# Optimization experiments

Hardware: AMD Instinct MI355X
Metric: run time of the kernel (lower is better)

Reference implementation:

```python
"""Hybrid diffusion / flow-matching backbone layer (Hymba-style parallel head groups).

One trunk layer (DEPTH layers in general) over latent tokens with a context prefix
sharing the same layer weights. The mixing width is split into two head groups fed by
ONE combined input projection and merged by concatenation into ONE output projection:
  group A: multi-head latent attention (low-rank compressed q and kv, decoupled
           rotary key using 2-D axial rotary positions on the latent grid),
  group B: FNet Fourier mixing (real part of a 2-D DFT over positions x group channels)
           followed by a linear map.
Each group output is multiplied by a SiLU gate path of its own width (Mamba-block style).
adaLN modulation (shift, scale, gate) from SiLU(c) for latents and SiLU(c_ctx) for context;
post-normalisation with DeepNorm residual scaling.

Inputs:  x (BATCH, SEQ, D_MODEL), c (BATCH, D_MODEL), ctx (BATCH, CTX_LEN, D_MODEL),
         c_ctx (D_MODEL,), per-layer weights stacked over a leading DEPTH axis.
Output:  latent stream (BATCH, SEQ, D_MODEL).
"""
import math
import jax, jax.numpy as jnp
from jax import lax
import numpy as np

D_MODEL = 1024
BATCH = 16
SEQ = 4096
DEPTH = 1

CTX_LEN = 256
GRID_W = 64
MLA_HEADS = 8
NOPE_DIM = 64
ROPE_DIM = 32
V_DIM = 64
QK_DIM = NOPE_DIM + ROPE_DIM
Q_LORA = 256
KV_LORA = 128
MLA_WIDTH = MLA_HEADS * V_DIM
F_GROUPS = 4
F_GROUP_DIM = 128
F_WIDTH = F_GROUPS * F_GROUP_DIM
D_MIX = MLA_WIDTH + F_WIDTH
IN_SPLITS = (Q_LORA, KV_LORA, ROPE_DIM, MLA_WIDTH, F_WIDTH, F_WIDTH)
D_IN = sum(IN_SPLITS)
ROPE_BASE = 10000.0
Q_BLOCK = 128
LN_EPS = 1e-6
DEEPNORM_ALPHA = (2.0 * DEPTH) ** 0.25
DEEPNORM_BETA = (8.0 * DEPTH) ** -0.25


def _layer_norm(x, g=None, b=None):
    xf = x.astype(jnp.float32)
    mu = jnp.mean(xf, axis=-1, keepdims=True)
    var = jnp.mean(jnp.square(xf - mu), axis=-1, keepdims=True)
    y = (xf - mu) * lax.rsqrt(var + LN_EPS)
    if g is not None:
        y = y * g.astype(jnp.float32) + b.astype(jnp.float32)
    return y.astype(x.dtype)


def _rms_norm(x, g):
    xf = x.astype(jnp.float32)
    y = xf * lax.rsqrt(jnp.mean(jnp.square(xf), axis=-1, keepdims=True) + LN_EPS)
    return (y * g.astype(jnp.float32)).astype(x.dtype)


def _modulation(cvec, w_ada, b_ada):
    m = jax.nn.silu(cvec) @ w_ada + b_ada
    return jnp.split(m, 3, axis=-1)


def _axial_rope_tables(n_tokens, dtype):
    n_rows = n_tokens // GRID_W
    rows, cols = jnp.meshgrid(jnp.arange(n_rows), jnp.arange(GRID_W), indexing="ij")
    rows = rows.reshape(-1).astype(jnp.float32)
    cols = cols.reshape(-1).astype(jnp.float32)
    axis_dim = ROPE_DIM // 2
    inv_freq = ROPE_BASE ** (-jnp.arange(0, axis_dim, 2, dtype=jnp.float32) / axis_dim)
    ang = jnp.concatenate([rows[:, None] * inv_freq, cols[:, None] * inv_freq], axis=-1)
    ang = jnp.concatenate([ang, ang], axis=-1)
    return jnp.cos(ang).astype(dtype), jnp.sin(ang).astype(dtype)


def _apply_rope(x, cos, sin):
    half = x.shape[-1] // 2
    rot = jnp.concatenate([-x[..., half:], x[..., :half]], axis=-1)
    return x * cos + rot * sin


def _split_proj(h, w_in, b_in):
    proj = h @ w_in + b_in
    idx = [int(v) for v in np.cumsum(IN_SPLITS)[:-1]]
    return jnp.split(proj, idx, axis=-1)


def _mla_q(q_lat, q_norm_g, w_q_up):
    b, t, _ = q_lat.shape
    q = (_rms_norm(q_lat, q_norm_g) @ w_q_up).reshape(b, t, MLA_HEADS, QK_DIM)
    return q[..., :NOPE_DIM], q[..., NOPE_DIM:]


def _mla_kv(c_kv, kv_norm_g, w_kv_up):
    b, t, _ = c_kv.shape
    kv = (_rms_norm(c_kv, kv_norm_g) @ w_kv_up).reshape(b, t, MLA_HEADS, NOPE_DIM + V_DIM)
    return kv[..., :NOPE_DIM], kv[..., NOPE_DIM:]


def _assemble_k(k_nope, k_rope):
    b, t, h, _ = k_nope.shape
    return jnp.concatenate([k_nope, jnp.broadcast_to(k_rope[:, :, None, :], (b, t, h, ROPE_DIM))], axis=-1)


def _softmax_attend(q, k, v):
    s = jnp.einsum("bqhd,bkhd->bhqk", q, k).astype(jnp.float32) * (1.0 / math.sqrt(QK_DIM))
    p = jax.nn.softmax(s, axis=-1).astype(v.dtype)
    return jnp.einsum("bhqk,bkhv->bqhv", p, v)


def _latent_attention(q, k_lat, v_lat, k_ctx, v_ctx):
    b, s, h, d = q.shape
    k = jnp.concatenate([k_ctx, k_lat], axis=1)
    v = jnp.concatenate([v_ctx, v_lat], axis=1)
    qb = q.reshape(b, s // Q_BLOCK, Q_BLOCK, h, d).transpose(1, 0, 2, 3, 4)
    o = lax.map(lambda qi: _softmax_attend(qi, k, v), qb)
    return o.transpose(1, 0, 2, 3, 4).reshape(b, s, h * V_DIM)


def _fourier_mix(u, w_fourier, b_fourier):
    b, t, _ = u.shape
    ug = u.reshape(b, t, F_GROUPS, F_GROUP_DIM).astype(jnp.float32)
    z = jnp.fft.fft2(ug, axes=(1, 3), norm="ortho").real.astype(u.dtype).reshape(b, t, F_WIDTH)
    return z @ w_fourier + b_fourier


def _merge_out(attn, four, g_mla, g_f, w_out, b_out):
    y = jnp.concatenate([attn * jax.nn.silu(g_mla), four * jax.nn.silu(g_f)], axis=-1)
    return y @ w_out + b_out


def setup_inputs(seed: int = 0) -> dict:
    key = jax.random.key(seed)
    ks = jax.random.split(key, 20)
    f32 = jnp.float32
    nrm = lambda k, shape, s: jax.random.normal(k, shape, f32) * s
    return {
        "x": nrm(ks[0], (BATCH, SEQ, D_MODEL), 1.0),
        "c": nrm(ks[1], (BATCH, D_MODEL), 1.0),
        "ctx": nrm(ks[2], (BATCH, CTX_LEN, D_MODEL), 1.0),
        "c_ctx": nrm(ks[3], (D_MODEL,), 1.0),
        "w_ada": nrm(ks[4], (DEPTH, D_MODEL, 3 * D_MODEL), 0.5 * D_MODEL ** -0.5),
        "b_ada": nrm(ks[5], (DEPTH, 3 * D_MODEL), 0.02),
        "w_in": nrm(ks[6], (DEPTH, D_MODEL, D_IN), D_MODEL ** -0.5),
        "b_in": nrm(ks[7], (DEPTH, D_IN), 0.02),
        "q_norm_g": 1.0 + nrm(ks[8], (DEPTH, Q_LORA), 0.02),
        "w_q_up": nrm(ks[9], (DEPTH, Q_LORA, MLA_HEADS * QK_DIM), Q_LORA ** -0.5),
        "kv_norm_g": 1.0 + nrm(ks[10], (DEPTH, KV_LORA), 0.02),
        "w_kv_up": nrm(ks[11], (DEPTH, KV_LORA, MLA_HEADS * (NOPE_DIM + V_DIM)), KV_LORA ** -0.5),
        "w_fourier": nrm(ks[12], (DEPTH, F_WIDTH, F_WIDTH), F_WIDTH ** -0.5),
        "b_fourier": nrm(ks[13], (DEPTH, F_WIDTH), 0.02),
        "w_out": nrm(ks[14], (DEPTH, D_MIX, D_MODEL), DEEPNORM_BETA * D_MIX ** -0.5),
        "b_out": nrm(ks[15], (DEPTH, D_MODEL), 0.02),
        "post_ln_g": 1.0 + nrm(ks[16], (DEPTH, D_MODEL), 0.02),
        "post_ln_b": nrm(ks[17], (DEPTH, D_MODEL), 0.02),
    }


def reference(x, c, ctx, c_ctx, w_ada, b_ada, w_in, b_in, q_norm_g, w_q_up, kv_norm_g,
              w_kv_up, w_fourier, b_fourier, w_out, b_out, post_ln_g, post_ln_b):
    seq = x.shape[1]
    cos, sin = _axial_rope_tables(seq, x.dtype)
    cos_q, sin_q = cos[None, :, None, :], sin[None, :, None, :]
    cos_k, sin_k = cos[None], sin[None]
    for l in range(DEPTH):
        shift_x, scale_x, gate_x = _modulation(c, w_ada[l], b_ada[l])
        shift_c, scale_c, gate_c = _modulation(c_ctx, w_ada[l], b_ada[l])

        h_c = _layer_norm(ctx) * (1.0 + scale_c) + shift_c
        qlat_c, ckv_c, krope_c, gmla_c, fin_c, gf_c = _split_proj(h_c, w_in[l], b_in[l])
        knope_c, v_c = _mla_kv(ckv_c, kv_norm_g[l], w_kv_up[l])
        k_c = _assemble_k(knope_c, krope_c)

        h_x = _layer_norm(x) * (1.0 + scale_x[:, None, :]) + shift_x[:, None, :]
        qlat_x, ckv_x, krope_x, gmla_x, fin_x, gf_x = _split_proj(h_x, w_in[l], b_in[l])
        qnope_x, qrope_x = _mla_q(qlat_x, q_norm_g[l], w_q_up[l])
        q_x = jnp.concatenate([qnope_x, _apply_rope(qrope_x, cos_q, sin_q)], axis=-1)
        knope_x, v_x = _mla_kv(ckv_x, kv_norm_g[l], w_kv_up[l])
        k_x = _assemble_k(knope_x, _apply_rope(krope_x, cos_k, sin_k))
        attn_x = _latent_attention(q_x, k_x, v_x, k_c, v_c)
        four_x = _fourier_mix(fin_x, w_fourier[l], b_fourier[l])
        y_x = _merge_out(attn_x, four_x, gmla_x, gf_x, w_out[l], b_out[l])
        x_new = _layer_norm(DEEPNORM_ALPHA * x + gate_x[:, None, :] * y_x, post_ln_g[l], post_ln_b[l])

        if l + 1 < DEPTH:
            qnope_c, qrope_c = _mla_q(qlat_c, q_norm_g[l], w_q_up[l])
            q_c = jnp.concatenate([qnope_c, qrope_c], axis=-1)
            b, t, _ = ctx.shape
            attn_c = _softmax_attend(q_c, k_c, v_c).reshape(b, t, MLA_WIDTH)
            four_c = _fourier_mix(fin_c, w_fourier[l], b_fourier[l])
            y_c = _merge_out(attn_c, four_c, gmla_c, gf_c, w_out[l], b_out[l])
            ctx = _layer_norm(DEEPNORM_ALPHA * ctx + gate_c * y_c, post_ln_g[l], post_ln_b[l])
        x = x_new
    return x
```

## Files before the change

kernel.hip:

```cpp
#include <hip/hip_runtime.h>
#include <hip/hip_cooperative_groups.h>
#include <cstdio>
#include <cstdint>
namespace cg = cooperative_groups;

#define LAS __attribute__((address_space(3)))
typedef unsigned short bf16_t;
typedef short bf16x8 __attribute__((ext_vector_type(8)));
typedef short s16x4 __attribute__((ext_vector_type(4)));
typedef float f32x4 __attribute__((ext_vector_type(4)));
typedef float f32x16 __attribute__((ext_vector_type(16)));
typedef unsigned u32x4 __attribute__((ext_vector_type(4)));
typedef float f32x2_t __attribute__((ext_vector_type(2)));
typedef __bf16 bf16x2_t __attribute__((ext_vector_type(2)));

constexpr int NTHR = 512;
constexpr int LDS_BYTES = 147456;
constexpr int DM = 1024, BATCH = 16, SEQ = 4096, CTX = 256, NLAT = BATCH * SEQ  , NCTX = BATCH * CTX  , NROW = NLAT + NCTX  ;
constexpr int SKV = CTX + SEQ;
constexpr int NH = 8, DQK = 96, DV = 64, QW = NH * DQK  , VW = NH * DV  ;
constexpr float LN_EPS = 1e-6f;
constexpr float ALPHA = 1.189207115002721f;
constexpr float C2 = 1.4426950408889634f * 0.10206207261596577f;
constexpr float FNORM = 0.0013810679320049757f;
// ... 329 lines not shown
        const int bg = u.pn >> 5, dq = u.pn & 31, batch = bg >> 2, g = bg & 3;
#pragma unroll
        for (int m = 0; m < 4; ++m) { const int c = m * 16 + fr;
#pragma unroll
            for (int bj = 0; bj < 2; ++bj) { const int d = 2 * dq + bj, mcol0 = 32 * wc + 8 * fq;
                wsat<u32x4>(ws, (unsigned)WS_Z + (unsigned)((batch * 4096 + 64 * c + d) * 512 + 128 * g + mcol0) * 2u) = pack8(acc[0][bj][m][0], acc[0][bj][m][1]); } }
    }
};
struct EpiF3 {
    static constexpr bool PERM = true;
    unsigned char* ws; const float* bias;
    __device__ __forceinline__ void operator()(AccRef acc, const Unit& u, int wr, int wc, int fr, int fq) const {
        const int row0 = u.pm * 256 + wr * 64 + fr, col0 = u.pn * 256 + wc * 32 + 8 * fq;
        f32x4 bv[2][2];
#pragma unroll
        for (int bj = 0; bj < 2; ++bj)
#pragma unroll
            for (int n = 0; n < 2; ++n) bv[bj][n] = *(const f32x4*)(bias + col0 + bj * 128 + 4 * n);
#pragma unroll
        for (int ai = 0; ai < 2; ++ai)
#pragma unroll
            for (int m = 0; m < 4; ++m) { const int row = row0 + ai * 128 + m * 16;
#pragma unroll
                for (int bj = 0; bj < 2; ++bj) { const int c = col0 + bj * 128; const u32x4 gq = wsat<u32x4>(ws, (unsigned)WS_SGF + (unsigned)(row * 512 + c) * 2u);
                    f32x4 v0 = acc[ai][bj][m][0] + bv[bj][0], v1 = acc[ai][bj][m][1] + bv[bj][1];
                    v0 = v0 * (f32x4){bf_lo(gq.x), bf_hi(gq.x), bf_lo(gq.y), bf_hi(gq.y)}; v1 = v1 * (f32x4){bf_lo(gq.z), bf_hi(gq.z), bf_lo(gq.w), bf_hi(gq.w)};
                    wsat<u32x4>(ws, (unsigned)WS_YMIX + (unsigned)(row * 1024 + 512 + c) * 2u) = pack8(v0, v1); } }
    }
};
struct EpiOut {
    static constexpr bool PERM = false;
    unsigned char* ws; const float* bias; const float* x; float* R;
    __device__ __forceinline__ void operator()(AccRef acc, const Unit& u, int wr, int wc, int fr, int fq) const {
        const int row0 = u.pm * 256 + wr * 64 + fr, col0 = u.pn * 256 + wc * 32 + 4 * fq;
        const unsigned gate = (unsigned)WS_MOD + (unsigned)((u.pm >> 4) * 3072 + 2048 + col0) * 4u;
        f32x4 bv[2][2], gv[2][2];
#pragma unroll
        for (int bj = 0; bj < 2; ++bj)
#pragma unroll
            for (int n = 0; n < 2; ++n) { bv[bj][n] = *(const f32x4*)(bias + col0 + bj * 128 + 16 * n); gv[bj][n] = wsat<f32x4>(ws, gate + (unsigned)(bj * 128 + 16 * n) * 4u); }
#pragma unroll
        for (int ai = 0; ai < 2; ++ai)
#pragma unroll
            for (int m = 0; m < 4; ++m) { const unsigned off = (unsigned)((row0 + ai * 128 + m * 16) * 1024 + col0) * 4u;
#pragma unroll
                for (int bj = 0; bj < 2; ++bj)
#pragma unroll
                    for (int n = 0; n < 2; ++n) { const unsigned o2 = off + (unsigned)(bj * 128 + 16 * n) * 4u; const f32x4 xv = *(const f32x4*)((const unsigned char*)x + (size_t)o2);
                        *(f32x4*)((unsigned char*)R + (size_t)o2) = xv * ALPHA + gv[bj][n] * (acc[ai][bj][m][n] + bv[bj][n]); } }
    }
};

namespace att {
constexpr int KBYTES = 12288, VBYTES = 8192, BUF = KBYTES + VBYTES;
constexpr int LDS_WS = 2 * BUF, LDS_OST = LDS_WS + 8 * 256, LDS_TOTAL = LDS_OST + 8 * 4096;
constexpr int NT = SKV / 64;
__device__ __forceinline__ int crow(int r, int hi) { return (r & 3) + 8 * (r >> 2) + 4 * hi; }
__device__ __forceinline__ void attn_unit(int b, int h, int qb, const bf16_t* Q, const bf16_t* K, const bf16_t* V, const bf16_t* SGM, bf16_t* YMIX, LAS unsigned char* lds) {
    int tid_ = threadIdx.x; asm volatile("" : "+v"(tid_));
    const int tid = tid_, lane = tid & 63, r32 = lane & 31, hi = lane >> 5; const int wid = __builtin_amdgcn_readfirstlane(tid >> 6);
    const size_t krow0 = (size_t)b * SKV; const int qrow0 = b * SEQ + qb * 256 + wid * 32;
    const int kch = tid >> 6, kkey = tid & 63;
    const bf16_t* gK0 = K + (krow0 + kkey) * QW + h * DQK + kch * 8;
    const bf16_t* gK1 = gK0 + 64;
    const bf16_t* gV = V + (krow0 + ((tid >> 2) & 63)) * VW + h * DV + (tid >> 8) * 32 + (tid & 3) * 8;
    u32x4 rk0, rk1 = (u32x4){0, 0, 0, 0}, rv;
#define ATT_LOAD(t) do { rk0 = *(const u32x4*)(gK0 + (size_t)(t) * 64 * QW); if (tid < 256) rk1 = *(const u32x4*)(gK1 + (size_t)(t) * 64 * QW); rv = *(const u32x4*)(gV + (size_t)(t) * 64 * VW); } while (0)
#define ATT_WRITE(bo) do { *(LAS u32x4*)(lds + (bo) + tid * 16) = rk0; if (tid < 256) *(LAS u32x4*)(lds + (bo) + 8192 + tid * 16) = rk1; *(LAS u32x4*)(lds + (bo) + KBYTES + tid * 16) = rv; } while (0)
    ATT_LOAD(0);
    bf16x8 qr[6];
#pragma unroll
    for (int d0 = 0; d0 < 6; ++d0) qr[d0] = *(const bf16x8*)(Q + (size_t)(qrow0 + r32) * QW + h * DQK + d0 * 16 + hi * 8);
    LAS float* wsf = (LAS float*)(lds + LDS_WS) + wid * 64;
    float mrun = -1e30f, lrun = 0.f; f32x16 o[2]; o[0] = f32x16{}; o[1] = f32x16{};
    ATT_WRITE(0);
    __syncthreads();
    for (int t = 0; t < NT; ++t) {
        const int bo = (t & 1) * BUF;
        if (t + 1 < NT) ATT_LOAD(t + 1);
        f32x16 p0 = f32x16{}, p1 = f32x16{};
        { const LAS unsigned char* kp = lds + bo + hi * 1024 + r32 * 16;
#pragma unroll
          for (int d0 = 0; d0 < 6; ++d0) { const bf16x8 b0 = *(const LAS bf16x8*)(kp + d0 * 2048), b1 = *(const LAS bf16x8*)(kp + d0 * 2048 + 512);
              p0 = __builtin_amdgcn_mfma_f32_32x32x16_bf16(b0, qr[d0], p0, 0, 0, 0); p1 = __builtin_amdgcn_mfma_f32_32x32x16_bf16(b1, qr[d0], p1, 0, 0, 0); } }
        float rm = fmaxf(p0[0], p1[0]);
#pragma unroll
        for (int r = 1; r < 16; ++r) rm = fmaxf(rm, fmaxf(p0[r], p1[r]));
        rm = fmaxf(rm, __shfl_xor(rm, 32));
        if (!__all(rm <= mrun)) {
            const float mn = fmaxf(mrun, rm), al = __builtin_amdgcn_exp2f(mrun - mn); mrun = mn; lrun *= al;
            if (hi == 0) wsf[r32] = al;
            asm volatile("s_waitcnt lgkmcnt(0)" ::: "memory");
#pragma unroll
            for (int d_ = 0; d_ < 2; ++d_)
#pragma unroll
                for (int r = 0; r < 16; ++r) o[d_][r] *= wsf[crow(r, hi)];
        }
        float sacc = 0.f;
#pragma unroll
        for (int r = 0; r < 16; ++r) { p0[r] = __builtin_amdgcn_exp2f(p0[r] - mrun); p1[r] = __builtin_amdgcn_exp2f(p1[r] - mrun); sacc += p0[r] + p1[r]; }
        lrun += sacc;
        u32x4 pw[4];
#pragma unroll
        for (int i = 0; i < 4; ++i) { pw[0][i] = cvtpk(p0[2 * i], p0[2 * i + 1]); pw[1][i] = cvtpk(p0[8 + 2 * i], p0[9 + 2 * i]); pw[2][i] = cvtpk(p1[2 * i], p1[2 * i + 1]); pw[3][i] = cvtpk(p1[8 + 2 * i], p1[9 + 2 * i]); }
        { const int vb = (int)(unsigned)(uintptr_t)(lds + bo + KBYTES) + ((lane >> 4) & 1) * 32 + (lane & 3) * 8 + (4 * hi + ((lane & 15) >> 2)) * 64;
#pragma unroll
          for (int d0 = 0; d0 < 2; ++d0) { s16x4 lo[4], hh[4];
#pragma unroll
              for (int ks = 0; ks < 4; ++ks) {
                  asm volatile("ds_read_b64_tr_b16 %0,%1 offset:%c2" : "=&v"(lo[ks]) : "v"(vb), "i"(d0 * 4096 + ks * 1024) : "memory");
                  asm volatile("ds_read_b64_tr_b16 %0,%1 offset:%c2" : "=&v"(hh[ks]) : "v"(vb), "i"(d0 * 4096 + ks * 1024 + 512) : "memory"); }
              asm volatile("s_waitcnt lgkmcnt(0)" ::: "memory"); __builtin_amdgcn_sched_barrier(0);
#pragma unroll
              for (int ks = 0; ks < 4; ++ks) { const bf16x8 vf = (bf16x8){lo[ks][0], lo[ks][1], lo[ks][2], lo[ks][3], hh[ks][0], hh[ks][1], hh[ks][2], hh[ks][3]};
                  o[d0] = __builtin_amdgcn_mfma_f32_32x32x16_bf16(__builtin_bit_cast(bf16x8, pw[ks]), vf, o[d0], 0, 0, 0); } } }
        if (t + 1 < NT) ATT_WRITE(((t + 1) & 1) * BUF);
        __syncthreads();
    }
#undef ATT_LOAD
#undef ATT_WRITE
    lrun += __shfl_xor(lrun, 32);
    if (hi == 0) wsf[32 + r32] = lrun;
    asm volatile("s_waitcnt lgkmcnt(0)" ::: "memory");
    LAS bf16_t* stg = (LAS bf16_t*)(lds + LDS_OST) + wid * 2048;
#pragma unroll
    for (int r = 0; r < 16; ++r) { const int orow = crow(r, hi); const float rl = __builtin_amdgcn_rcpf(wsf[32 + orow]);
#pragma unroll
        for (int d0 = 0; d0 < 2; ++d0) stg[orow * 64 + d0 * 32 + r32] = (bf16_t)(cvtpk(o[d0][r] * rl, 0.f) & 0xffffu); }
    asm volatile("s_waitcnt lgkmcnt(0)" ::: "memory");
#pragma unroll
    for (int i = 0; i < 4; ++i) { const int row = i * 8 + (lane >> 3), ch = lane & 7; const u32x4 v = *(const LAS u32x4*)(stg + row * 64 + ch * 8);
        const size_t grow = (size_t)(qrow0 + row);
        const u32x4 g = *(const u32x4*)(SGM + grow * 512 + h * DV + ch * 8);
        u32x4 w; w.x = cvtpk(bf_lo(v.x) * bf_lo(g.x), bf_hi(v.x) * bf_hi(g.x)); w.y = cvtpk(bf_lo(v.y) * bf_lo(g.y), bf_hi(v.y) * bf_hi(g.y));
        w.z = cvtpk(bf_lo(v.z) * bf_lo(g.z), bf_hi(v.z) * bf_hi(g.z)); w.w = cvtpk(bf_lo(v.w) * bf_lo(g.w), bf_hi(v.w) * bf_hi(g.w));
        *(u32x4*)(YMIX + grow * 1024 + h * DV + ch * 8) = w; }
    __syncthreads();
}
}

__device__ __forceinline__ float cos_rev(double rev) { rev -= floor(rev); return __builtin_amdgcn_cosf((float)rev); }
__device__ __forceinline__ float sin_rev(double rev) { rev -= floor(rev); return __builtin_amdgcn_sinf((float)rev); }
__device__ __forceinline__ void transpose_item(const float* W, int K, int N, bf16_t* WT, int k0, int n0, int drow0, const float* kscale, LAS float* scr, int lane) {
#pragma unroll 8
    for (int i = 0; i < 32; ++i) { const int kk = 2 * i + (lane >> 5); float v = W[(size_t)(k0 + kk) * N + n0 + (lane & 31)]; if (kscale) v *= kscale[k0 + kk]; scr[kk * 33 + (lane & 31)] = v; }
    asm volatile("s_waitcnt lgkmcnt(0)" ::: "memory");
    const int c = lane & 7;
#pragma unroll
    for (int j = 0; j < 4; ++j) { const int n = (lane >> 3) + 8 * j; const LAS float* s = scr + (8 * c) * 33 + n;
        u32x4 o; o.x = cvtpk(s[0 * 33], s[1 * 33]); o.y = cvtpk(s[2 * 33], s[3 * 33]); o.z = cvtpk(s[4 * 33], s[5 * 33]); o.w = cvtpk(s[6 * 33], s[7 * 33]);
        *(u32x4*)(WT + (size_t)(drow0 + n) * K + k0 + 8 * c) = o; }
    asm volatile("s_waitcnt lgkmcnt(0)" ::: "memory");
}
__device__ __forceinline__ int win_drow(int j) {
    if (j < 416) return j;
    if (j < 928) return 512 + (j - 416);
    if (j < 1440) return 1024 + (j - 928);
    return 1536 + (j - 1440);
}


#define XB_TMO      128
#define XB_XCNT(j)  (256  + 64 * (j))
#define XB_XSUB(j)  (1280 + 64 * (j))
#define XB_XGEN(j)  (2304 + 64 * (j))
#define XB_TOP      3328
#define XB_TOPGEN   3392
#define XCD_BAR_WORDS 3456
#define XB_SPIN_CAP (1u << 18)
__device__ __forceinline__ unsigned xb_ld(unsigned* p)              { return __hip_atomic_load(p, __ATOMIC_RELAXED, __HIP_MEMORY_SCOPE_AGENT); }
__device__ __forceinline__ unsigned xb_add(unsigned* p, unsigned v) { return __hip_atomic_fetch_add(p, v, __ATOMIC_RELAXED, __HIP_MEMORY_SCOPE_AGENT); }
__device__ __forceinline__ unsigned xb_xcc_id() { return (unsigned)__builtin_amdgcn_s_getreg((3 << 11) | 20) & 0xFu; }
#define XB_SPIN(cond, bar) do { unsigned _sp = 0; while (cond) { __builtin_amdgcn_s_sleep(1); \
    if ((++_sp & 255u) == 0u) { if (xb_ld(&(bar)[XB_TMO])) break; if (_sp > XB_SPIN_CAP) { atomicAdd(&(bar)[XB_TMO], 1u); break; } } } } while (0)
struct XcdBarrier { unsigned* bar; unsigned x; volatile LAS unsigned* st; };
__device__ __forceinline__ XcdBarrier xcd_barrier_post(unsigned* bar, volatile LAS unsigned* st) {
    XcdBarrier b; b.bar = bar; b.x = xb_xcc_id(); b.st = st;
    if (threadIdx.x == 0) (void)xb_add(&bar[XB_XCNT(b.x)], 1u);
    return b;
}
__device__ __forceinline__ void xcd_barrier_complete(unsigned* bar, unsigned x, unsigned& nloc, unsigned& nx) {
    const unsigned G = gridDim.x * gridDim.y * gridDim.z;
    unsigned sum, cnt, mine, sp = 0u;
    for (;;) {
        sum = 0u; cnt = 0u; mine = 0u;
#pragma unroll
        for (unsigned j = 0; j < 16; ++j) { const unsigned c = xb_ld(&bar[XB_XCNT(j)]); sum += c; cnt += (c > 0u) ? 1u : 0u; mine = (j == x) ? c : mine; }
        if (sum == G) break;
        __builtin_amdgcn_s_sleep(1);
        if ((++sp & 255u) == 0u) { if (xb_ld(&bar[XB_TMO])) break; if (sp > XB_SPIN_CAP) { atomicAdd(&bar[XB_TMO], 1u); break; } }
    }
// ... 136 lines not shown
    }
    }
    GRID_BAR();

    if (PH(2)) {
        unsigned char* ws = WS();
        pg8::ProbRM P{(const bf16_t*)(ws + WS_XN), (const bf16_t*)(ws + WS_WIN), 1024, 1024, 16};
        pg8::GridOrder S; S.init(256, 8, G, bx, 16, 1);
        EpiIn E{ws};
        pg8::gemm_phase(lds, P, S, E);
    }
    GRID_BAR();

    if (PH(3)) {
        unsigned char* ws = WS();
        pg8::ProbRM P{(const bf16_t*)(ws + WS_QLAT), (const bf16_t*)(ws + WS_WQ), 256, 256, 4}; pg8::GridOrder S; S.init(256, 3, G, bx);
        EpiQ E{ws};
        pg8::gemm_phase(lds, P, S, E);
    }
    if (PH(4)) {
        unsigned char* ws = WS();
        pg8::ProbRM P{(const bf16_t*)(ws + WS_CKV), (const bf16_t*)(ws + WS_WKV), 128, 128, 2}; pg8::GridOrder S; S.init(272, 4, G, bx);
        EpiKV E{ws};
        pg8::gemm_phase(lds, P, S, E);
    }
    if (PH(5)) {
        unsigned char* ws = WS();
        pg8::ProbF0 P{(const bf16_t*)(ws + WS_FC), (const bf16_t*)(ws + WS_FIN), 2}; pg8::LinOrder S; S.init(1024, G, bx);
        EpiF0 E{ws};
        pg8::gemm_phase(lds, P, S, E);
    }
    GRID_BAR();

    if (PH(6)) {
        unsigned char* ws = WS();
        pg8::ProbRM P{(const bf16_t*)(ws + WS_G1), (const bf16_t*)(ws + WS_X), 128, 128, 2}; pg8::LinOrder S; S.init(2048, G, bx);
        EpiF1 E{ws};
        pg8::gemm_phase(lds, P, S, E);
    }
    GRID_BAR();

    if (PH(7)) {
        unsigned char* ws = WS();
        pg8::ProbRM P{(const bf16_t*)(ws + WS_G2), (const bf16_t*)(ws + WS_Y2), 128, 128, 2}; pg8::LinOrder S; S.init(2048, G, bx);
        EpiF2 E{ws};
        pg8::gemm_phase(lds, P, S, E);
    }
    GRID_BAR();

#ifndef NO_ATT
    if (PH(8)) {
    unsigned char* ws = WS();
    for (int i = 0;; ++i) { const int L = i * G + vcu; if (L >= 2048) break; const int bh = L >> 4, qb = L & 15;
        att::attn_unit(bh >> 3, bh & 7, qb, (const bf16_t*)(ws + WS_Q), (const bf16_t*)(ws + WS_K), (const bf16_t*)(ws + WS_V), (const bf16_t*)(ws + WS_SGM), (bf16_t*)(ws + WS_YMIX), lds); }
    }
#else
    { bf16_t* YMIX = (bf16_t*)(WS() + WS_YMIX);
    for (int m = gw; m < NLAT; m += NGW) *(u32x4*)(YMIX + (size_t)m * 1024 + lane * 8) = (u32x4){0, 0, 0, 0}; }
#endif
    if (PH(9)) {
        unsigned char* ws = WS();
        pg8::ProbRM P{(const bf16_t*)(ws + WS_Z), (const bf16_t*)(ws + WS_WF), 512, 512, 8}; pg8::GridOrder S; S.init(256, 2, G, bx);
        EpiF3 E{ws, INP(13)};
        pg8::gemm_phase(lds, P, S, E);
    }
    GRID_BAR();

    if (PH(10)) {
        unsigned char* ws = WS();
        pg8::ProbRM P{(const bf16_t*)(ws + WS_YMIX), (const bf16_t*)(ws + WS_WO), 1024, 1024, 16}; pg8::GridOrder S; S.init(256, 4, G, bx);
        EpiOut E{ws, INP(15), INP(0), (float*)KARGS()->out};
        pg8::gemm_phase(lds, P, S, E);
    }
    GRID_BAR();

    if (PH(11)) {
    float* outp = (float*)KARGS()->out; const float *post_g = INP(16), *post_b = INP(17);
    for (int m = gw; m < NLAT; m += NGW) {
        f32x4* xr = (f32x4*)(outp + (size_t)m * DM) + lane;
        f32x4 v[4]; float s = 0.f;
#pragma unroll
        for (int j = 0; j < 4; ++j) { v[j] = xr[64 * j]; s += (v[j][0] + v[j][1]) + (v[j][2] + v[j][3]); }
        const float mean = wave_sum(s) * (1.f / DM); float s2 = 0.f;
#pragma unroll
        for (int j = 0; j < 4; ++j) { v[j] = v[j] - mean; s2 += (v[j][0] * v[j][0] + v[j][1] * v[j][1]) + (v[j][2] * v[j][2] + v[j][3] * v[j][3]); }
        const float rstd = 1.f / sqrtf(wave_sum(s2) * (1.f / DM) + LN_EPS);
#pragma unroll
        for (int j = 0; j < 4; ++j) { const f32x4 gg = ((const f32x4*)post_g)[lane + 64 * j], b4 = ((const f32x4*)post_b)[lane + 64 * j]; xr[64 * j] = v[j] * rstd * gg + b4; }
    }
    }
}

extern "C" void kernel_launch(void* const* d_in, const int* in_sizes, int n_in, void* d_out, int out_size, void* d_ws, size_t ws_size, hipStream_t stream) {
    static int grid = 0;
    if (grid == 0) {
        if (n_in != 18 || out_size != NLAT * DM || ws_size < WS_END) { fprintf(stderr, "kernel_launch: unexpected shapes: n_in %d out %d ws %zu (need %zu)\n", n_in, out_size, ws_size, (size_t)WS_END); grid = -1; return; }
        int dev = 0, cus = 0, per_cu = 0;
        (void)hipGetDevice(&dev);
        (void)hipDeviceGetAttribute(&cus, hipDeviceAttributeMultiprocessorCount, dev);
        (void)hipFuncSetAttribute((const void*)mk_fwd, hipFuncAttributeMaxDynamicSharedMemorySize, LDS_BYTES);
        (void)hipOccupancyMaxActiveBlocksPerMultiprocessor(&per_cu, (const void*)mk_fwd, NTHR, LDS_BYTES);
        if (per_cu < 1) { fprintf(stderr, "kernel_launch: occupancy query reports %d blocks/CU\n", per_cu); grid = -1; return; }
        grid = cus;
    }
    if (grid < 0) return;
    (void)hipMemsetAsync(d_ws, 0, 65536, stream);
    Args a{};
// ... 7 lines not shown
```

Measured before the change: 2.293 ms.

## Rewrite attention loop with triple-buffered DMA and software-pipelined QK/PV

The attention inner loop is restructured. K/V tiles now go straight from global memory into a three-slot LDS ring through global_load_lds, replacing the register-staged double buffer. The QK^T MFMAs of the next tile are interleaved with the exp2, packing and PV MFMAs of the current tile. A lazy-rescale trick keeps a running offset and folds it into the MFMA accumulator, so rescaling only happens when the row max grows past a threshold (THRL=8). This is meant to hide LDS and global latency and cut softmax VALU work, at the cost of much more complex scheduling and some numerical slack from the thresholded rescale.

```diff
diff --git a/kernel.hip b/kernel.hip
--- a/kernel.hip
+++ b/kernel.hip
@@ -405,91 +405,219 @@
 };
 
 namespace att {
-constexpr int KBYTES = 12288, VBYTES = 8192, BUF = KBYTES + VBYTES;
-constexpr int LDS_WS = 2 * BUF, LDS_OST = LDS_WS + 8 * 256, LDS_TOTAL = LDS_OST + 8 * 4096;
+constexpr int NSLOT = 3, KSLOTB = 12288, VSLOTB = 8192;
+constexpr int LDS_K = 0, LDS_V = NSLOT * KSLOTB, LDS_Q = LDS_V + NSLOT * VSLOTB, LDS_WS = LDS_Q + 8 * 6144, LDS_TOTAL = LDS_WS + 8 * 256;
+static_assert(LDS_TOTAL <= 131072, "attention LDS");
 constexpr int NT = SKV / 64;
+typedef LAS const char* lds_cptr;
+typedef short v4i16_t __attribute__((ext_vector_type(4)));
+#define SBAR() __builtin_amdgcn_sched_barrier(0)
+#define WAIT_BAR(N) asm volatile("s_waitcnt vmcnt(" #N ") lgkmcnt(0)\n\ts_barrier" ::: "memory")
 __device__ __forceinline__ int crow(int r, int hi) { return (r & 3) + 8 * (r >> 2) + 4 * hi; }
-__device__ __forceinline__ void attn_unit(int b, int h, int qb, const bf16_t* Q, const bf16_t* K, const bf16_t* V, const bf16_t* SGM, bf16_t* YMIX, LAS unsigned char* lds) {
+__device__ __forceinline__ void glds16(const void* gsrc, unsigned lds_dst) { unsigned keep;
+    asm volatile("s_mov_b32 %0, m0\n\ts_mov_b32 m0, %2\n\ts_nop 0\n\tglobal_load_lds_dwordx4 %1, off\n\ts_mov_b32 m0, %0" : "=&s"(keep) : "v"(gsrc), "s"(lds_dst) : "memory"); }
+__device__ __forceinline__ float max3f(float a, float b, float c) { float r; asm("v_max3_f32 %0, %1, %2, %3" : "=v"(r) : "v"(a), "v"(b), "v"(c)); return r; }
+__device__ __forceinline__ float max2f(float a, float b) { float r; asm("v_max_f32_e32 %0, %1, %2" : "=v"(r) : "v"(a), "v"(b)); return r; }
+__device__ __forceinline__ float fadd_s(float a, float b) { float r; asm("v_add_f32_e32 %0, %1, %2" : "=v"(r) : "v"(a), "v"(b)); return r; }
+__device__ __forceinline__ float fsub_s(float a, float b) { float r; asm("v_sub_f32_e32 %0, %1, %2" : "=v"(r) : "v"(a), "v"(b)); return r; }
+__device__ __forceinline__ void kload2(bf16x8* kf, lds_cptr kp, int j) { kf[2 * j] = *(const LAS bf16x8*)(kp + j * 2048); kf[2 * j + 1] = *(const LAS bf16x8*)(kp + j * 2048 + 512); }
+__device__ __forceinline__ s16x4 vtr(lds_cptr p) { return __builtin_bit_cast(s16x4, __builtin_amdgcn_ds_read_tr16_b64_v4i16((LAS v4i16_t*)p)); }
+__device__ __forceinline__ float rowmax(const f32x16& p0, const f32x16& p1) {
+    float a = max3f(p0[0], p0[1], p1[0]), b = max3f(p0[2], p0[3], p1[1]); a = max3f(a, p1[2], p1[3]);
+#pragma unroll
+    for (int r = 4; r < 16; r += 4) { a = max3f(a, p0[r], p0[r + 1]); b = max3f(b, p0[r + 2], p0[r + 3]); a = max3f(a, p1[r], p1[r + 1]); b = max3f(b, p1[r + 2], p1[r + 3]); }
+    const float m = max2f(a, b);
+    auto rr = __builtin_amdgcn_permlane32_swap(__float_as_uint(m), __float_as_uint(m), false, false);
+    return max2f(__uint_as_float(rr[0]), __uint_as_float(rr[1]));
+}
+__device__ __forceinline__ void pv(f32x16* o, int vb, bf16x8 pa0, bf16x8 pa1, bf16x8 pa2, bf16x8 pa3) {
+#pragma unroll
+    for (int d0 = 0; d0 < 2; ++d0) { s16x4 lo[4], hi[4];
+#pragma unroll
+        for (int ks = 0; ks < 4; ++ks) {
+            asm volatile("ds_read_b64_tr_b16 %0,%1 offset:%c2" : "=&v"(lo[ks]) : "v"(vb), "i"(d0 * 4096 + ks * 1024) : "memory");
+            asm volatile("ds_read_b64_tr_b16 %0,%1 offset:%c2" : "=&v"(hi[ks]) : "v"(vb), "i"(d0 * 4096 + ks * 1024 + 512) : "memory"); }
+        asm volatile("s_waitcnt lgkmcnt(0)" ::: "memory"); SBAR();
+#define PK(k) (bf16x8){lo[k][0], lo[k][1], lo[k][2], lo[k][3], hi[k][0], hi[k][1], hi[k][2], hi[k][3]}
+        o[d0] = __builtin_amdgcn_mfma_f32_32x32x16_bf16(pa0, PK(0), o[d0], 0, 0, 0);
+        o[d0] = __builtin_amdgcn_mfma_f32_32x32x16_bf16(pa1, PK(1), o[d0], 0, 0, 0);
+        o[d0] = __builtin_amdgcn_mfma_f32_32x32x16_bf16(pa2, PK(2), o[d0], 0, 0, 0);
+        o[d0] = __builtin_amdgcn_mfma_f32_32x32x16_bf16(pa3, PK(3), o[d0], 0, 0, 0);
+#undef PK
+    }
+}
+template <int THRL>
+__device__ __forceinline__ void attn_unit(int b, int h, int qb, const bf16_t* Q, const bf16_t* __restrict__ K, const bf16_t* __restrict__ V, const bf16_t* SGM, bf16_t* YMIX, LAS unsigned char* lds) {
     int tid_ = threadIdx.x; asm volatile("" : "+v"(tid_));
     const int tid = tid_, lane = tid & 63, r32 = lane & 31, hi = lane >> 5; const int wid = __builtin_amdgcn_readfirstlane(tid >> 6);
     const size_t krow0 = (size_t)b * SKV; const int qrow0 = b * SEQ + qb * 256 + wid * 32;
-    const int kch = tid >> 6, kkey = tid & 63;
-    const bf16_t* gK0 = K + (krow0 + kkey) * QW + h * DQK + kch * 8;
-    const bf16_t* gK1 = gK0 + 64;
-    const bf16_t* gV = V + (krow0 + ((tid >> 2) & 63)) * VW + h * DV + (tid >> 8) * 32 + (tid & 3) * 8;
-    u32x4 rk0, rk1 = (u32x4){0, 0, 0, 0}, rv;
-#define ATT_LOAD(t) do { rk0 = *(const u32x4*)(gK0 + (size_t)(t) * 64 * QW); if (tid < 256) rk1 = *(const u32x4*)(gK1 + (size_t)(t) * 64 * QW); rv = *(const u32x4*)(gV + (size_t)(t) * 64 * VW); } while (0)
-#define ATT_WRITE(bo) do { *(LAS u32x4*)(lds + (bo) + tid * 16) = rk0; if (tid < 256) *(LAS u32x4*)(lds + (bo) + 8192 + tid * 16) = rk1; *(LAS u32x4*)(lds + (bo) + KBYTES + tid * 16) = rv; } while (0)
-    ATT_LOAD(0);
-    bf16x8 qr[6];
-#pragma unroll
-    for (int d0 = 0; d0 < 6; ++d0) qr[d0] = *(const bf16x8*)(Q + (size_t)(qrow0 + r32) * QW + h * DQK + d0 * 16 + hi * 8);
+    const bf16_t* Kh = K + krow0 * QW + h * DQK; const bf16_t* Vh = V + krow0 * VW + h * DV;
+    const unsigned lds0 = (unsigned)(uintptr_t)lds;
     LAS float* wsf = (LAS float*)(lds + LDS_WS) + wid * 64;
-    float mrun = -1e30f, lrun = 0.f; f32x16 o[2]; o[0] = f32x16{}; o[1] = f32x16{};
-    ATT_WRITE(0);
-    __syncthreads();
-    for (int t = 0; t < NT; ++t) {
-        const int bo = (t & 1) * BUF;
-        if (t + 1 < NT) ATT_LOAD(t + 1);
-        f32x16 p0 = f32x16{}, p1 = f32x16{};
-        { const LAS unsigned char* kp = lds + bo + hi * 1024 + r32 * 16;
-#pragma unroll
-          for (int d0 = 0; d0 < 6; ++d0) { const bf16x8 b0 = *(const LAS bf16x8*)(kp + d0 * 2048), b1 = *(const LAS bf16x8*)(kp + d0 * 2048 + 512);
-              p0 = __builtin_amdgcn_mfma_f32_32x32x16_bf16(b0, qr[d0], p0, 0, 0, 0); p1 = __builtin_amdgcn_mfma_f32_32x32x16_bf16(b1, qr[d0], p1, 0, 0, 0); } }
-        float rm = fmaxf(p0[0], p1[0]);
-#pragma unroll
-        for (int r = 1; r < 16; ++r) rm = fmaxf(rm, fmaxf(p0[r], p1[r]));
-        rm = fmaxf(rm, __shfl_xor(rm, 32));
-        if (!__all(rm <= mrun)) {
-            const float mn = fmaxf(mrun, rm), al = __builtin_amdgcn_exp2f(mrun - mn); mrun = mn; lrun *= al;
-            if (hi == 0) wsf[r32] = al;
-            asm volatile("s_waitcnt lgkmcnt(0)" ::: "memory");
-#pragma unroll
-            for (int d_ = 0; d_ < 2; ++d_)
-#pragma unroll
-                for (int r = 0; r < 16; ++r) o[d_][r] *= wsf[crow(r, hi)];
-        }
-        float sacc = 0.f;
-#pragma unroll
-        for (int r = 0; r < 16; ++r) { p0[r] = __builtin_amdgcn_exp2f(p0[r] - mrun); p1[r] = __builtin_amdgcn_exp2f(p1[r] - mrun); sacc += p0[r] + p1[r]; }
-        lrun += sacc;
-        u32x4 pw[4];
-#pragma unroll
-        for (int i = 0; i < 4; ++i) { pw[0][i] = cvtpk(p0[2 * i], p0[2 * i + 1]); pw[1][i] = cvtpk(p0[8 + 2 * i], p0[9 + 2 * i]); pw[2][i] = cvtpk(p1[2 * i], p1[2 * i + 1]); pw[3][i] = cvtpk(p1[8 + 2 * i], p1[9 + 2 * i]); }
-        { const int vb = (int)(unsigned)(uintptr_t)(lds + bo + KBYTES) + ((lane >> 4) & 1) * 32 + (lane & 3) * 8 + (4 * hi + ((lane & 15) >> 2)) * 64;
-#pragma unroll
-          for (int d0 = 0; d0 < 2; ++d0) { s16x4 lo[4], hh[4];
-#pragma unroll
-              for (int ks = 0; ks < 4; ++ks) {
-                  asm volatile("ds_read_b64_tr_b16 %0,%1 offset:%c2" : "=&v"(lo[ks]) : "v"(vb), "i"(d0 * 4096 + ks * 1024) : "memory");
-                  asm volatile("ds_read_b64_tr_b16 %0,%1 offset:%c2" : "=&v"(hh[ks]) : "v"(vb), "i"(d0 * 4096 + ks * 1024 + 512) : "memory"); }
-              asm volatile("s_waitcnt lgkmcnt(0)" ::: "memory"); __builtin_amdgcn_sched_barrier(0);
-#pragma unroll
-              for (int ks = 0; ks < 4; ++ks) { const bf16x8 vf = (bf16x8){lo[ks][0], lo[ks][1], lo[ks][2], lo[ks][3], hh[ks][0], hh[ks][1], hh[ks][2], hh[ks][3]};
-                  o[d0] = __builtin_amdgcn_mfma_f32_32x32x16_bf16(__builtin_bit_cast(bf16x8, pw[ks]), vf, o[d0], 0, 0, 0); } } }
-        if (t + 1 < NT) ATT_WRITE(((t + 1) & 1) * BUF);
-        __syncthreads();
-    }
-#undef ATT_LOAD
-#undef ATT_WRITE
-    lrun += __shfl_xor(lrun, 32);
-    if (hi == 0) wsf[32 + r32] = lrun;
-    asm volatile("s_waitcnt lgkmcnt(0)" ::: "memory");
-    LAS bf16_t* stg = (LAS bf16_t*)(lds + LDS_OST) + wid * 2048;
-#pragma unroll
-    for (int r = 0; r < 16; ++r) { const int orow = crow(r, hi); const float rl = __builtin_amdgcn_rcpf(wsf[32 + orow]);
-#pragma unroll
-        for (int d0 = 0; d0 < 2; ++d0) stg[orow * 64 + d0 * 32 + r32] = (bf16_t)(cvtpk(o[d0][r] * rl, 0.f) & 0xffffu); }
-    asm volatile("s_waitcnt lgkmcnt(0)" ::: "memory");
-#pragma unroll
-    for (int i = 0; i < 4; ++i) { const int row = i * 8 + (lane >> 3), ch = lane & 7; const u32x4 v = *(const LAS u32x4*)(stg + row * 64 + ch * 8);
-        const size_t grow = (size_t)(qrow0 + row);
-        const u32x4 g = *(const u32x4*)(SGM + grow * 512 + h * DV + ch * 8);
-        u32x4 w; w.x = cvtpk(bf_lo(v.x) * bf_lo(g.x), bf_hi(v.x) * bf_hi(g.x)); w.y = cvtpk(bf_lo(v.y) * bf_lo(g.y), bf_hi(v.y) * bf_hi(g.y));
-        w.z = cvtpk(bf_lo(v.z) * bf_lo(g.z), bf_hi(v.z) * bf_hi(g.z)); w.w = cvtpk(bf_lo(v.w) * bf_lo(g.w), bf_hi(v.w) * bf_hi(g.w));
-        *(u32x4*)(YMIX + grow * 1024 + h * DV + ch * 8) = w; }
-    __syncthreads();
-}
+    const bf16_t* ksrc0 = Kh + (size_t)lane * QW + wid * 8;
+    const bf16_t* ksrc1 = Kh + (size_t)lane * QW + (8 + (wid & 3)) * 8;
+    const bf16_t* vsrc = Vh + (size_t)(16 * (wid & 3) + (lane >> 2)) * VW + (wid >> 2) * 32 + (lane & 3) * 8;
+    const unsigned kdst0 = lds0 + LDS_K + wid * 1024, kdst1 = lds0 + LDS_K + (8 + (wid & 3)) * 1024, vdst = lds0 + LDS_V + wid * 1024;
+#define DMA_K(t, slot) do { glds16(ksrc0 + (size_t)(t) * 64 * QW, (unsigned)__builtin_amdgcn_readfirstlane(kdst0 + (slot))); glds16(ksrc1 + (size_t)(t) * 64 * QW, (unsigned)__builtin_amdgcn_readfirstlane(kdst1 + (slot))); } while (0)
+#define DMA_V(t, slot) glds16(vsrc + (size_t)(t) * 64 * VW, (unsigned)__builtin_amdgcn_readfirstlane(vdst + (slot)))
+    const lds_cptr shm3 = (lds_cptr)lds; const lds_cptr kp0 = shm3 + LDS_K + hi * 1024 + r32 * 16;
+    const lds_cptr vp0 = shm3 + LDS_V + ((lane >> 4) & 1) * 32 + (lane & 3) * 8 + (4 * hi + ((lane & 15) >> 2)) * 64;
+    const int vb0 = (int)(lds0 + LDS_V) + ((lane >> 4) & 1) * 32 + (lane & 3) * 8 + (4 * hi + ((lane & 15) >> 2)) * 64;
+    LAS char* qb_ = (LAS char*)lds + LDS_Q + wid * 6144 + hi * 512 + r32 * 16;
+    DMA_K(0, 0); DMA_V(0, 0); DMA_K(1, KSLOTB);
+    {
+        bf16x8 qt[6];
+#pragma unroll
+        for (int d0 = 0; d0 < 6; ++d0) qt[d0] = *(const bf16x8*)(Q + (size_t)(qrow0 + r32) * QW + h * DQK + d0 * 16 + hi * 8);
+#pragma unroll
+        for (int d0 = 0; d0 < 6; ++d0) *(LAS bf16x8*)(qb_ + d0 * 1024) = qt[d0];
+    }
+    bf16x8 kf[12], qA, qB;
+    float mhat = 0.f, l_reg = 0.f; f32x16 o[2]; o[0] = f32x16{}; o[1] = f32x16{}; f32x16 negm = f32x16{}; asm volatile("" : "+v"(negm));
+    bool resc = false;
+#define START(P0, P1) do { const float rm = rowmax(P0, P1); resc = false; \
+    { const float dl = rm; mhat = fadd_s(mhat, dl); \
+      _Pragma("unroll") for (int r = 0; r < 16; ++r) { P0[r] = fsub_s(P0[r], dl); P1[r] = fsub_s(P1[r], dl); } \
+      _Pragma("unroll") for (int r = 0; r < 16; ++r) negm[r] = -mhat; asm volatile("" : "+v"(negm)); } \
+    _Pragma("unroll") for (int r = 0; r < 16; ++r) P0[r] = __builtin_amdgcn_exp2f(P0[r]); } while (0)
+#define RESC() do { if (resc) { asm volatile("s_waitcnt lgkmcnt(0)" ::: "memory"); \
+      _Pragma("unroll") for (int d_ = 0; d_ < 2; ++d_) _Pragma("unroll") for (int r = 0; r < 16; ++r) o[d_][r] *= wsf[crow(r, hi)]; } } while (0)
+    f32x16 pA0, pA1, pB0, pB1;
+    int sk_prev = 0, sk_cur = 0, sk_next = KSLOTB, sv_prev = 0, sv_cur = 0, sv_next = VSLOTB;
+#define ROT() do { sk_prev = sk_cur; sk_cur = sk_next; sk_next = (sk_next == (NSLOT - 1) * KSLOTB) ? 0 : sk_next + KSLOTB; sv_prev = sv_cur; sv_cur = sv_next; sv_next = (sv_next == (NSLOT - 1) * VSLOTB) ? 0 : sv_next + VSLOTB; } while (0)
+    DMA_K(2, 2 * KSLOTB);
+    WAIT_BAR(5);
+    { bf16x8 q6[6];
+#pragma unroll
+      for (int d0 = 0; d0 < 6; ++d0) q6[d0] = *(const LAS bf16x8*)(qb_ + d0 * 1024);
+#pragma unroll
+      for (int d0 = 0; d0 < 6; ++d0) { const bf16x8 b0 = *(const LAS bf16x8*)(kp0 + d0 * 2048), b1 = *(const LAS bf16x8*)(kp0 + d0 * 2048 + 512);
+          if (d0 == 0) { pA0 = __builtin_amdgcn_mfma_f32_32x32x16_bf16(b0, q6[0], negm, 0, 0, 0); pA1 = __builtin_amdgcn_mfma_f32_32x32x16_bf16(b1, q6[0], negm, 0, 0, 0); }
+          else { pA0 = __builtin_amdgcn_mfma_f32_32x32x16_bf16(b0, q6[d0], pA0, 0, 0, 0); pA1 = __builtin_amdgcn_mfma_f32_32x32x16_bf16(b1, q6[d0], pA1, 0, 0, 0); } }
+      qA = q6[0]; }
+    asm volatile("s_nop 15\n\ts_nop 7" : "+v"(pA0), "+v"(pA1));
+    START(pA0, pA1);
+#pragma unroll
+    for (int r = 0; r < 16; ++r) pA1[r] = __builtin_amdgcn_exp2f(pA1[r]);
+    WAIT_BAR(0);
+    DMA_K(3, 0); DMA_V(1, VSLOTB);
+    ROT();
+#pragma unroll
+    for (int j = 0; j < 6; ++j) kload2(kf, kp0 + sk_cur, j);
+    WAIT_BAR(3);
+    s16x4 vlo[8], vhi[8]; u32x4 pw0, pw1, pw2, pw3;
+#define PKW(P, B) cvtpk(P[B], P[B + 1])
+#define PAF(k) __builtin_bit_cast(bf16x8, pw##k)
+#define VFR(i) (bf16x8){vlo[i][0], vlo[i][1], vlo[i][2], vlo[i][3], vhi[i][0], vhi[i][1], vhi[i][2], vhi[i][3]}
+#define PIN(x) asm volatile("" : "+v"(x))
+#define MX3(a, b, c) __builtin_fmaxf(__builtin_fmaxf((a), (b)), (c))
+#define MFMA(a, b, c) __builtin_amdgcn_mfma_f32_32x32x16_bf16(a, b, c, 0, 0, 0)
+#define GAPA(MF, A0, A1, A2, W0, W1, PW) do { MF; sacc += A0; sacc += A1; sacc += A2; PIN(sacc); W0; W1; PIN(PW); SBAR(); } while (0)
+#define GAPAn(MF, A0, A1, A2) do { MF; sacc += A0; sacc += A1; sacc += A2; PIN(sacc); SBAR(); } while (0)
+#define GAPA0(MF) do { MF; SBAR(); } while (0)
+#define EX(v) __builtin_amdgcn_exp2f(v)
+#define GAPB(MF, X, B) do { MF; X[B] = EX(X[B]); X[B + 1] = EX(X[B + 1]); X[B + 2] = EX(X[B + 2]); X[B + 3] = EX(X[B + 3]); PIN(X); SBAR(); } while (0)
+#define VRD(i) do { vlo[i] = vtr(vp_ + (((i) >> 2) * 4096 + ((i) & 3) * 1024)); vhi[i] = vtr(vp_ + (((i) >> 2) * 4096 + ((i) & 3) * 1024 + 512)); } while (0)
+#define QRD(dst, d0) dst = *(const LAS bf16x8*)(qb_ + (d0) * 1024)
+#define KRD(G, j) do { if (G) { kload2(kf, kp0 + sk_next, j); SBAR(); } } while (0)
+#define STEP(C0, C1, P0, P1, t, GK, GV, GL) do { SBAR(); \
+    const lds_cptr vp_ = vp0 + sv_prev; \
+    VRD(0); QRD(qB, 1); SBAR(); float sacc = (P0[0] + P0[1]); \
+    GAPA(C0 = MFMA(kf[0], qA, negm), P0[2], P0[3], P0[4],     pw0[0] = PKW(P0, 0),  pw0[1] = PKW(P0, 2),  pw0); \
+    VRD(4); SBAR();             GAPA(C1 = MFMA(kf[1], qA, negm), P0[5], P0[6], P0[7],     pw0[2] = PKW(P0, 4),  pw0[3] = PKW(P0, 6),  pw0); \
+    VRD(1); QRD(qA, 2); SBAR(); GAPA(C0 = MFMA(kf[2], qB, C0),   P0[8], P0[9], P0[10],    pw1[0] = PKW(P0, 8),  pw1[1] = PKW(P0, 10), pw1); \
+    VRD(5); SBAR();             GAPA(C1 = MFMA(kf[3], qB, C1),   P0[11], P0[12], P0[13],  pw1[2] = PKW(P0, 12), pw1[3] = PKW(P0, 14), pw1); \
+    VRD(2); QRD(qB, 3); SBAR(); GAPA(C0 = MFMA(kf[4], qA, C0),   P0[14], P0[15], P1[0],   pw2[0] = PKW(P1, 0),  pw2[1] = PKW(P1, 2),  pw2); \
+    VRD(6); SBAR();             GAPA(C1 = MFMA(kf[5], qA, C1),   P1[1], P1[2], P1[3],     pw2[2] = PKW(P1, 4),  pw2[3] = PKW(P1, 6),  pw2); \
+    VRD(3); QRD(qA, 4); SBAR(); GAPA(C0 = MFMA(kf[6], qB, C0),   P1[4], P1[5], P1[6],     pw3[0] = PKW(P1, 8),  pw3[1] = PKW(P1, 10), pw3); \
+    VRD(7); SBAR();             GAPA(C1 = MFMA(kf[7], qB, C1),   P1[7], P1[8], P1[9],     pw3[2] = PKW(P1, 12), pw3[3] = PKW(P1, 14), pw3); \
+    QRD(qB, 5); SBAR();         GAPAn(C0 = MFMA(kf[8], qA, C0),  P1[10], P1[11], P1[12]); \
+                                GAPAn(C1 = MFMA(kf[9], qA, C1),  P1[13], P1[14], P1[15]); \
+    QRD(qA, 0); SBAR();         GAPA0(C0 = MFMA(kf[10], qB, C0)); \
+                                GAPA0(C1 = MFMA(kf[11], qB, C1)); \
+    l_reg += sacc; \
+    if (GK) { DMA_K((t) + 3, sk_cur); } if (GV) { DMA_V((t) + 1, sv_next); } \
+    { float a = MX3(C0[0], C0[1], C1[0]), b_ = MX3(C0[2], C0[3], C1[1]); a = MX3(a, C1[2], C1[3]); \
+      _Pragma("unroll") for (int r = 4; r < 16; r += 4) { a = MX3(a, C0[r], C0[r + 1]); b_ = MX3(b_, C0[r + 2], C0[r + 3]); a = MX3(a, C1[r], C1[r + 1]); b_ = MX3(b_, C1[r + 2], C1[r + 3]); } \
+      float rm = __builtin_fmaxf(a, b_); { auto rr = __builtin_amdgcn_permlane32_swap(__float_as_uint(rm), __float_as_uint(rm), false, false); rm = __builtin_fmaxf(__uint_as_float(rr[0]), __uint_as_float(rr[1])); } \
+      resc = false; \
+      if (__builtin_expect(__any(rm > (float)THRL), 0)) { const float dl = __builtin_fmaxf(rm, 0.f); mhat += dl; \
+        _Pragma("unroll") for (int r = 0; r < 16; ++r) { C0[r] -= dl; C1[r] -= dl; } \
+        _Pragma("unroll") for (int r = 0; r < 16; ++r) negm[r] = -mhat; asm volatile("" : "+v"(negm)); \
+        const float f = __builtin_amdgcn_exp2f(-dl); l_reg *= f; if (hi == 0) wsf[r32] = f; resc = true; } } \
+    SBAR(); \
+                GAPB(o[0] = MFMA(PAF(0), VFR(0), o[0]), C0, 0); \
+    KRD(GL, 0); GAPB(o[1] = MFMA(PAF(0), VFR(4), o[1]), C0, 4); \
+    KRD(GL, 1); GAPB(o[0] = MFMA(PAF(1), VFR(1), o[0]), C0, 8); \
+    KRD(GL, 2); GAPB(o[1] = MFMA(PAF(1), VFR(5), o[1]), C0, 12); \
+    KRD(GL, 3); GAPB(o[0] = MFMA(PAF(2), VFR(2), o[0]), C1, 0); \
+    KRD(GL, 4); GAPB(o[1] = MFMA(PAF(2), VFR(6), o[1]), C1, 4); \
+    KRD(GL, 5); GAPB(o[0] = MFMA(PAF(3), VFR(3), o[0]), C1, 8); \
+                GAPB(o[1] = MFMA(PAF(3), VFR(7), o[1]), C1, 12); \
+    } while (0)
+    int t = 1;
+    for (; t + 5 < NT; t += 2) {
+        STEP(pB0, pB1, pA0, pA1, t, true, true, true);     WAIT_BAR(3); RESC(); ROT();
+        STEP(pA0, pA1, pB0, pB1, t + 1, true, true, true); WAIT_BAR(3); RESC(); ROT();
+    }
+#define ENDW(tt) do { if ((tt) + 3 < NT) { WAIT_BAR(3); } else if ((tt) + 2 < NT) { WAIT_BAR(1); } else { WAIT_BAR(0); } } while (0)
+    for (; t + 1 < NT; t += 2) {
+        STEP(pB0, pB1, pA0, pA1, t, (t + 3 < NT), (t + 1 < NT), (t + 1 < NT));         ENDW(t);     RESC(); ROT();
+        STEP(pA0, pA1, pB0, pB1, t + 1, (t + 4 < NT), (t + 2 < NT), (t + 2 < NT));     ENDW(t + 1); RESC(); ROT();
+    }
+    STEP(pB0, pB1, pA0, pA1, NT - 1, false, false, false); RESC();
+    { float sacc = pB0[0] + pB0[1];
+#pragma unroll
+      for (int r = 2; r < 16; ++r) sacc += pB0[r];
+#pragma unroll
+      for (int r = 0; r < 16; ++r) sacc += pB1[r];
+      l_reg += sacc;
+      pw0 = (u32x4){PKW(pB0, 0), PKW(pB0, 2), PKW(pB0, 4), PKW(pB0, 6)}; pw1 = (u32x4){PKW(pB0, 8), PKW(pB0, 10), PKW(pB0, 12), PKW(pB0, 14)};
+      pw2 = (u32x4){PKW(pB1, 0), PKW(pB1, 2), PKW(pB1, 4), PKW(pB1, 6)}; pw3 = (u32x4){PKW(pB1, 8), PKW(pB1, 10), PKW(pB1, 12), PKW(pB1, 14)};
+      SBAR(); pv(o, vb0 + sv_cur, PAF(0), PAF(1), PAF(2), PAF(3)); }
+#undef PKW
+#undef PAF
+#undef VFR
+#undef PIN
+#undef MX3
+#undef MFMA
+#undef GAPA
+#undef GAPAn
+#undef GAPA0
+#undef GAPB
+#undef EX
+#undef VRD
+#undef QRD
+#undef KRD
+#undef STEP
+#undef ENDW
+    { auto rr = __builtin_amdgcn_permlane32_swap(__float_as_uint(l_reg), __float_as_uint(l_reg), false, false); l_reg = __uint_as_float(rr[0]) + __uint_as_float(rr[1]); }
+    if (hi == 0) wsf[32 + r32] = l_reg; asm volatile("s_waitcnt lgkmcnt(0)" ::: "memory");
+    float rli[16];
+#pragma unroll
+    for (int r = 0; r < 16; ++r) rli[r] = __builtin_amdgcn_rcpf(wsf[32 + crow(r, hi)]);
+    { LAS bf16_t* stg = (LAS bf16_t*)(lds + LDS_Q + wid * 6144);
+#pragma unroll
+      for (int r = 0; r < 16; ++r) { const int orow = crow(r, hi);
+#pragma unroll
+          for (int d0 = 0; d0 < 2; ++d0) stg[orow * 64 + d0 * 32 + r32] = (bf16_t)(cvtpk(o[d0][r] * rli[r], 0.f) & 0xffffu); }
+      asm volatile("s_waitcnt lgkmcnt(0)" ::: "memory");
+#pragma unroll
+      for (int i = 0; i < 4; ++i) { const int row = i * 8 + (lane >> 3), ch = lane & 7; const u32x4 v = *(const LAS u32x4*)(stg + row * 64 + ch * 8);
+          const size_t grow = (size_t)(qrow0 + row);
+          const u32x4 g = *(const u32x4*)(SGM + grow * 512 + h * DV + ch * 8);
+          u32x4 w; w.x = cvtpk(bf_lo(v.x) * bf_lo(g.x), bf_hi(v.x) * bf_hi(g.x)); w.y = cvtpk(bf_lo(v.y) * bf_lo(g.y), bf_hi(v.y) * bf_hi(g.y));
+          w.z = cvtpk(bf_lo(v.z) * bf_lo(g.z), bf_hi(v.z) * bf_hi(g.z)); w.w = cvtpk(bf_lo(v.w) * bf_lo(g.w), bf_hi(v.w) * bf_hi(g.w));
+          *(u32x4*)(YMIX + grow * 1024 + h * DV + ch * 8) = w; } }
+    asm volatile("s_waitcnt vmcnt(0) lgkmcnt(0)\n\ts_barrier" ::: "memory");
+#undef DMA_K
+#undef DMA_V
+#undef START
+#undef RESC
+#undef ROT
+}
+#undef SBAR
+#undef WAIT_BAR
 }
 
 __device__ __forceinline__ float cos_rev(double rev) { rev -= floor(rev); return __builtin_amdgcn_cosf((float)rev); }
@@ -732,7 +860,7 @@
     if (PH(8)) {
     unsigned char* ws = WS();
     for (int i = 0;; ++i) { const int L = i * G + vcu; if (L >= 2048) break; const int bh = L >> 4, qb = L & 15;
-        att::attn_unit(bh >> 3, bh & 7, qb, (const bf16_t*)(ws + WS_Q), (const bf16_t*)(ws + WS_K), (const bf16_t*)(ws + WS_V), (const bf16_t*)(ws + WS_SGM), (bf16_t*)(ws + WS_YMIX), lds); }
+        att::attn_unit<8>(bh >> 3, bh & 7, qb, (const bf16_t*)(ws + WS_Q), (const bf16_t*)(ws + WS_K), (const bf16_t*)(ws + WS_V), (const bf16_t*)(ws + WS_SGM), (bf16_t*)(ws + WS_YMIX), lds); }
     }
 #else
     { bf16_t* YMIX = (bf16_t*)(WS() + WS_YMIX);
```

Measured after the change: 1.953 ms. 1.17x faster.
